# Kernel tuning notes

Measured on AMD Instinct MI355X. Metric: run time of the kernel, lower is better.

## Reference

```python
"""Hybrid decoder layer: conditioned macaron SwiGLU FFNs around a parallel-branch token mixer.

One layer (DEPTH layers in general), all mixers causal:
  h = x + 0.5 * gate1(c) * SwiGLU_1(adaLN_1(RMSNorm(x), c))
  u = adaLN_2(RMSNorm(h), c)
  [q_sb,k_sb,v_sb | q_dn,k_dn,v_dn,z_dn,b_dn,a_dn | r_sb,r_dn] = u @ W_in   (one combined projection)
  y_sb = Up_sb(StickBreakingAttention(QKNorm(q_sb), QKNorm(k_sb), v_sb))   (8 heads x 64)
  y_dn = Up_dn(GatedDeltaNet(conv+silu(q,k,v), beta, decay, out-gate z))     (4 heads x 128)
  h = h + gate2(c) * W_out(sigmoid(r_sb) * y_sb + sigmoid(r_dn) * y_dn)
  out = h + 0.5 * gate3(c) * SwiGLU_2(adaLN_3(RMSNorm(h), c))
Inputs: x (BATCH, SEQ, D_MODEL), c (BATCH, D_MODEL), per-layer weights stacked on a leading DEPTH axis.
Output: (BATCH, SEQ, D_MODEL).
"""
import jax, jax.numpy as jnp
from jax import lax
import numpy as np

D_MODEL = 1024
BATCH = 8
SEQ = 2048
DEPTH = 1

SB_HEADS = 8
SB_HEAD_DIM = 64
SB_BLOCK = 128
DN_HEADS = 4
DN_KEY_DIM = 128
DN_VALUE_DIM = 128
DN_CONV = 4
DN_CHUNK = 64
D_FF = 2816
N_MOD = 9
EPS = 1e-6

SB_W = SB_HEADS * SB_HEAD_DIM
DN_QK_W = DN_HEADS * DN_KEY_DIM
DN_V_W = DN_HEADS * DN_VALUE_DIM
IN_SPLITS = (SB_W, SB_W, SB_W, DN_QK_W, DN_QK_W, DN_V_W, DN_V_W, DN_HEADS, DN_HEADS, D_MODEL, D_MODEL)
IN_WIDTH = 3 * SB_W + 2 * DN_QK_W + 2 * DN_V_W + 2 * DN_HEADS + 2 * D_MODEL


def rms_norm(x, gain):
    xf = x.astype(jnp.float32)
    y = xf * lax.rsqrt(jnp.mean(xf * xf, axis=-1, keepdims=True) + EPS)
    return (y * gain.astype(jnp.float32)).astype(x.dtype)


def l2_norm(x):
    xf = x.astype(jnp.float32)
    return xf * lax.rsqrt(jnp.sum(xf * xf, axis=-1, keepdims=True) + EPS)


def modulate(x, shift, scale):
    return x * (1.0 + scale) + shift


def swiglu(u, w_in, w_out):
    a, b = jnp.split(u @ w_in, 2, axis=-1)
    return (jax.nn.silu(a) * b) @ w_out


def causal_depthwise_conv(x, w):
    k = w.shape[0]
    return lax.conv_general_dilated(
        x, w[:, None, :].astype(x.dtype), window_strides=(1,), padding=[(k - 1, 0)],
        dimension_numbers=("NWC", "WIO", "NWC"), feature_group_count=x.shape[-1])


def stick_breaking_attention(q, k, v):
    seq = q.shape[2]
    scale = SB_HEAD_DIM ** -0.5
    outs = []
    for blk in range(seq // SB_BLOCK):
        start = blk * SB_BLOCK
        end = start + SB_BLOCK
        qb = q[:, :, start:end]
        kb = k[:, :, :end]
        vb = v[:, :, :end]
        z = jnp.einsum("bhqd,bhkd->bhqk", qb, kb, preferred_element_type=jnp.float32) * scale
        t_pos = start + jnp.arange(SB_BLOCK)[:, None]
        s_pos = jnp.arange(end)[None, :]
        causal = s_pos < t_pos
        log_beta = jax.nn.log_sigmoid(z)
        log_keep = jnp.where(causal, jax.nn.log_sigmoid(-z), 0.0)
        later = lax.cumsum(log_keep, axis=3, reverse=True) - log_keep
        w = jnp.where(causal, jnp.exp(log_beta + later), 0.0)
        outs.append(jnp.einsum("bhqk,bhkd->bhqd", w.astype(v.dtype), vb))
    return jnp.concatenate(outs, axis=2)


def gated_delta_rule_chunked(q, k, v, g, beta):
    bsz, seq, nh, dk = q.shape
    dv = v.shape[-1]
    c = DN_CHUNK
    n = seq // c
    f32 = jnp.float32
    q = q.astype(f32) * (dk ** -0.5)
    chunk = lambda a: a.astype(f32).transpose(0, 2, 1, 3).reshape(bsz, nh, n, c, a.shape[-1])
    q, k, v = chunk(q), chunk(k), chunk(v)
    g = jnp.cumsum(g.astype(f32).transpose(0, 2, 1).reshape(bsz, nh, n, c), axis=-1)
    beta = beta.astype(f32).transpose(0, 2, 1).reshape(bsz, nh, n, c)
    kb = k * beta[..., None]
    vb = v * beta[..., None]
    incl = jnp.tril(jnp.ones((c, c), dtype=bool))
    strict = jnp.tril(jnp.ones((c, c), dtype=bool), -1)
    diff = g[..., :, None] - g[..., None, :]
    decay = jnp.where(incl, jnp.exp(jnp.where(incl, diff, 0.0)), 0.0)
    lower = jnp.where(strict, jnp.einsum("bhnid,bhnjd->bhnij", kb, k) * decay, 0.0)
    rhs = jnp.concatenate([vb, kb * jnp.exp(g)[..., None]], axis=-1)
    sol = lax.linalg.triangular_solve(lower, rhs, left_side=True, lower=True, unit_diagonal=True)
    u, w = sol[..., :dv], sol[..., dv:]
    a_qk = jnp.where(incl, jnp.einsum("bhnid,bhnjd->bhnij", q, k) * decay, 0.0)

    def step(state, inp):
        q_c, k_c, u_c, w_c, g_c, a_c = inp
        v_new = u_c - jnp.matmul(w_c, state)
        o = jnp.matmul(q_c * jnp.exp(g_c)[..., None], state) + jnp.matmul(a_c, v_new)
        g_last = g_c[..., -1]
        k_dec = k_c * jnp.exp(g_last[..., None] - g_c)[..., None]
        state = state * jnp.exp(g_last)[..., None, None] + jnp.einsum("bhcd,bhce->bhde", k_dec, v_new)
        return state, o

    xs = tuple(jnp.moveaxis(a, 2, 0) for a in (q, k, u, w, g, a_qk))
    state0 = jnp.zeros((bsz, nh, dk, dv), f32)
    _, o = lax.scan(step, state0, xs)
    o = jnp.moveaxis(o, 0, 2).reshape(bsz, nh, seq, dv)
    return o.transpose(0, 2, 1, 3)


def hybrid_mixer(u, w_in, g_q_sb, g_k_sb, w_conv, a_log, dt_bias, g_dn_out, w_up_sb, w_up_dn, w_out):
    bsz, seq, _ = u.shape
    offsets = [int(o) for o in np.cumsum(IN_SPLITS)[:-1]]
    (q_sb, k_sb, v_sb, q_dn, k_dn, v_dn, z_dn, b_dn, a_dn, r_sb, r_dn) = jnp.split(u @ w_in, offsets, axis=-1)

    to_heads = lambda t: t.reshape(bsz, seq, SB_HEADS, SB_HEAD_DIM)
    q_a = rms_norm(to_heads(q_sb), g_q_sb).transpose(0, 2, 1, 3)
    k_a = rms_norm(to_heads(k_sb), g_k_sb).transpose(0, 2, 1, 3)
    v_a = to_heads(v_sb).transpose(0, 2, 1, 3)
    y_sb = stick_breaking_attention(q_a, k_a, v_a)
    y_sb = y_sb.transpose(0, 2, 1, 3).reshape(bsz, seq, SB_W) @ w_up_sb

    qkv = jax.nn.silu(causal_depthwise_conv(jnp.concatenate([q_dn, k_dn, v_dn], axis=-1), w_conv))
    q_b, k_b, v_b = jnp.split(qkv, [DN_QK_W, 2 * DN_QK_W], axis=-1)
    q_b = l2_norm(q_b.reshape(bsz, seq, DN_HEADS, DN_KEY_DIM))
    k_b = l2_norm(k_b.reshape(bsz, seq, DN_HEADS, DN_KEY_DIM))
    v_b = v_b.reshape(bsz, seq, DN_HEADS, DN_VALUE_DIM)
    beta = jax.nn.sigmoid(b_dn.astype(jnp.float32))
    g = -jnp.exp(a_log.astype(jnp.float32)) * jax.nn.softplus(a_dn.astype(jnp.float32) + dt_bias.astype(jnp.float32))
    o = gated_delta_rule_chunked(q_b, k_b, v_b, g, beta)
    o = rms_norm(o, g_dn_out) * jax.nn.silu(z_dn.reshape(bsz, seq, DN_HEADS, DN_VALUE_DIM).astype(jnp.float32))
    y_dn = o.reshape(bsz, seq, DN_V_W).astype(u.dtype) @ w_up_dn

    merged = jax.nn.sigmoid(r_sb) * y_sb + jax.nn.sigmoid(r_dn) * y_dn
    return merged @ w_out


def setup_inputs(seed: int = 0) -> dict:
    key = jax.random.key(seed)
    ks = jax.random.split(key, 24)
    nrm = lambda k, shape, fan_in: jax.random.normal(k, shape, jnp.float32) * (fan_in ** -0.5)
    gain = lambda k, shape: 1.0 + 0.02 * jax.random.normal(k, shape, jnp.float32)
    dt = jnp.exp(jax.random.uniform(ks[14], (DEPTH, DN_HEADS), jnp.float32, np.log(1e-3), np.log(1e-1)))
    return {
        "x": jax.random.normal(ks[0], (BATCH, SEQ, D_MODEL), jnp.float32),
        "c": jax.random.normal(ks[1], (BATCH, D_MODEL), jnp.float32),
        "w_ada": nrm(ks[2], (DEPTH, D_MODEL, N_MOD * D_MODEL), D_MODEL),
        "b_ada": 0.02 * jax.random.normal(ks[3], (DEPTH, N_MOD * D_MODEL), jnp.float32),
        "g_ffn1": gain(ks[4], (DEPTH, D_MODEL)),
        "w_ffn1_in": nrm(ks[5], (DEPTH, D_MODEL, 2 * D_FF), D_MODEL),
        "w_ffn1_out": nrm(ks[6], (DEPTH, D_FF, D_MODEL), D_FF),
        "g_mix": gain(ks[7], (DEPTH, D_MODEL)),
        "w_in": nrm(ks[8], (DEPTH, D_MODEL, IN_WIDTH), D_MODEL),
        "g_q_sb": gain(ks[9], (DEPTH, SB_HEAD_DIM)),
        "g_k_sb": gain(ks[10], (DEPTH, SB_HEAD_DIM)),
        "w_conv": nrm(ks[11], (DEPTH, DN_CONV, 2 * DN_QK_W + DN_V_W), DN_CONV),
        "a_log": jnp.log(jax.random.uniform(ks[12], (DEPTH, DN_HEADS), jnp.float32, 1.0, 16.0)),
        "dt_bias": dt + jnp.log(-jnp.expm1(-dt)),
        "g_dn_out": gain(ks[13], (DEPTH, DN_VALUE_DIM)),
        "w_up_sb": nrm(ks[15], (DEPTH, SB_W, D_MODEL), SB_W),
        "w_up_dn": nrm(ks[16], (DEPTH, DN_V_W, D_MODEL), DN_V_W),
        "w_out": nrm(ks[17], (DEPTH, D_MODEL, D_MODEL), D_MODEL),
        "g_ffn2": gain(ks[18], (DEPTH, D_MODEL)),
        "w_ffn2_in": nrm(ks[19], (DEPTH, D_MODEL, 2 * D_FF), D_MODEL),
        "w_ffn2_out": nrm(ks[20], (DEPTH, D_FF, D_MODEL), D_FF),
    }


def reference(x, c, w_ada, b_ada, g_ffn1, w_ffn1_in, w_ffn1_out, g_mix, w_in, g_q_sb, g_k_sb, w_conv,
              a_log, dt_bias, g_dn_out, w_up_sb, w_up_dn, w_out, g_ffn2, w_ffn2_in, w_ffn2_out):
    h = x
    cond = jax.nn.silu(c)
    for l in range(DEPTH):
        mod = cond @ w_ada[l] + b_ada[l]
        sh1, sc1, gt1, sh2, sc2, gt2, sh3, sc3, gt3 = [m[:, None, :] for m in jnp.split(mod, N_MOD, axis=-1)]
        u = modulate(rms_norm(h, g_ffn1[l]), sh1, sc1)
        h = h + 0.5 * gt1 * swiglu(u, w_ffn1_in[l], w_ffn1_out[l])
        u = modulate(rms_norm(h, g_mix[l]), sh2, sc2)
        h = h + gt2 * hybrid_mixer(u, w_in[l], g_q_sb[l], g_k_sb[l], w_conv[l], a_log[l], dt_bias[l],
                                   g_dn_out[l], w_up_sb[l], w_up_dn[l], w_out[l])
        u = modulate(rms_norm(h, g_ffn2[l]), sh3, sc3)
        h = h + 0.5 * gt3 * swiglu(u, w_ffn2_in[l], w_ffn2_out[l])
    return h.astype(x.dtype)
```

## Files before the change

kernel.hip:

```cpp
#include <hip/hip_runtime.h>
#include <hip/hip_cooperative_groups.h>
#include <cstdio>
namespace cg = cooperative_groups;

#define LAS __attribute__((address_space(3)))
typedef unsigned short bf16_t;
typedef short bf16x8 __attribute__((ext_vector_type(8)));
typedef float f32x4 __attribute__((ext_vector_type(4)));
typedef unsigned u32x4 __attribute__((ext_vector_type(4)));
typedef unsigned u32x2 __attribute__((ext_vector_type(2)));
typedef float f32x16 __attribute__((ext_vector_type(16)));
typedef float f32x2 __attribute__((ext_vector_type(2)));
typedef __bf16 nbf16x2 __attribute__((ext_vector_type(2)));

constexpr int T = 16384, D = 1024, SEQ = 2048, NB = 8, FF = 2816, NIN = 5632, INW = 5640, NMOD = 9216;
constexpr int C_QSB = 0, C_KSB = 512, C_VSB = 1024, C_QDN = 1536, C_KDN = 2048, C_VDN = 2560, C_ZDN = 3072, C_RSB = 3584, C_RDN = 4608;
constexpr float EPS = 1e-6f;
constexpr int LDS_BYTES = 163840, BST_OFF = LDS_BYTES - 64;
constexpr size_t MiB = 1024 * 1024;
constexpr size_t WS_MOD = 0, WS_BG = 512 * 1024, WS_SS = 242 * MiB, WS_W = 2 * MiB;
constexpr size_t W_FFIN = WS_W, W_FFOUT = W_FFIN + (size_t)2 * FF * D * 2, W_IN = W_FFOUT + (size_t)D * FF * 2, W_UPSB = W_IN + (size_t)NIN * D * 2,
                 W_UPDN = W_UPSB + (size_t)D * 512 * 2, W_OUT = W_UPDN + (size_t)D * 512 * 2, W_END = W_OUT + (size_t)D * D * 2;
constexpr size_t WS_U = 34 * MiB, WS_P = 66 * MiB, WS_F2IN = 242 * MiB;
static_assert(W_END <= WS_U, "weights overflow");
// ... 341 lines not shown
}
__device__ __forceinline__ void ffn_weight_items(const float* w_in, const float* w_out, bf16_t* wt_in, bf16_t* wt_out, LAS float* scr, int gw, int ngw, int lane, int lo = 0, int NIT = 2816 + 1408) {
    gw += lo;
    float tv[32];
#define TR_LOAD(d_) do { _Pragma("unroll") for (int i = 0; i < 32; ++i) tv[i] = (d_).W[(size_t)((d_).k0 + 2 * i + (lane >> 5)) * (d_).ldw + (d_).s0 + (lane & 31)]; } while (0)
    if (gw < NIT) { const TrD d0_ = ffn_item_desc(w_in, w_out, wt_in, wt_out, gw); TR_LOAD(d0_); }
    for (int it = gw; it < NIT; it += ngw) {
        const TrD d = ffn_item_desc(w_in, w_out, wt_in, wt_out, it);
#pragma unroll
        for (int i = 0; i < 32; ++i) scr[(2 * i + (lane >> 5)) * 33 + (lane & 31)] = tv[i];
        LDS_WAIT();
        if (it + ngw < NIT) { const TrD dn = ffn_item_desc(w_in, w_out, wt_in, wt_out, it + ngw); TR_LOAD(dn); }
        const int c = lane & 7;
#pragma unroll
        for (int j = 0; j < 4; ++j) { const int n = (lane >> 3) + 8 * j; const LAS float* s_ = scr + (8 * c) * 33 + n;
            u32x4 o; o.x = pk2(s_[0 * 33], s_[1 * 33]); o.y = pk2(s_[2 * 33], s_[3 * 33]); o.z = pk2(s_[4 * 33], s_[5 * 33]); o.w = pk2(s_[6 * 33], s_[7 * 33]);
            *(u32x4*)(d.WT + (size_t)(d.d0 + n) * d.ldk + d.k0 + 8 * c) = o; }
        LDS_WAIT();
    }
#undef TR_LOAD
}
__device__ __forceinline__ void mixer_weight_items(const Params& p, LAS float* scr, int gw, int ngw, int lane) {
    unsigned char* ws = p.ws;
    for (int it = gw; it < 2816 + 256 + 256 + 512; it += ngw) {
        int r = it;
        if (r < 2816) { const int kb = r / 176, nb = r % 176, d0 = nb * 32, s0 = d0 < C_RSB ? d0 : d0 + 8; transpose_item(p.in[I_WIN], INW, s0, kb * 64, (bf16_t*)(ws + W_IN), D, d0, scr, lane); continue; } r -= 2816;
        if (r < 256) { const int kb = r / 32, nb = r % 32; transpose_item(p.in[I_WUPSB], D, nb * 32, kb * 64, (bf16_t*)(ws + W_UPSB), D, nb * 32, scr, lane); continue; } r -= 256;
        if (r < 256) { const int kb = r / 32, nb = r % 32; transpose_item(p.in[I_WUPDN], D, nb * 32, kb * 64, (bf16_t*)(ws + W_UPSB) + 512, D, nb * 32, scr, lane); continue; } r -= 256;
        { const int kb = r / 32, nb = r % 32; transpose_item(p.in[I_WOUT], D, nb * 32, kb * 64, (bf16_t*)(ws + W_OUT), D, nb * 32, scr, lane); }
    }
}
__device__ __forceinline__ void mod_item(const Params& p, LAS unsigned char* lds, int cb, int tid, int wave, int lane) {
    asm volatile("" : "+v"(tid), "+v"(lane));
    LAS float* sc = (LAS float*)lds; LAS float* red = (LAS float*)(lds + 32768);
    for (int i = tid; i < NB * D; i += 512) sc[i] = fsilu(p.in[I_C][i]);
    __syncthreads();
    const float* wa = p.in[I_WADA] + cb * 64 + lane;
    float acc[NB];
#pragma unroll
    for (int b = 0; b < NB; ++b) acc[b] = 0.f;
    for (int k = wave * 128; k < wave * 128 + 128; k += 32) {
        float w[32];
#pragma unroll
        for (int e = 0; e < 32; ++e) w[e] = wa[(size_t)(k + e) * NMOD];
#pragma unroll
        for (int b = 0; b < NB; ++b)
#pragma unroll
            for (int e4 = 0; e4 < 8; ++e4) { const f32x4 s = *(const LAS f32x4*)(sc + b * D + k + 4 * e4); acc[b] += s[0] * w[4 * e4] + s[1] * w[4 * e4 + 1] + s[2] * w[4 * e4 + 2] + s[3] * w[4 * e4 + 3]; }
    }
#pragma unroll
    for (int b = 0; b < NB; ++b) red[(wave * NB + b) * 64 + lane] = acc[b];
    __syncthreads();
    { const int b = tid >> 6; float s = p.in[I_BADA][cb * 64 + lane];
#pragma unroll
        for (int w = 0; w < 8; ++w) s += red[(w * NB + b) * 64 + lane];
        ((float*)(p.ws + WS_MOD))[b * NMOD + cb * 64 + lane] = s; }
    __syncthreads();
}

template <bool DN>
__device__ __forceinline__ void norm_mod_phase(const Params& p, LAS unsigned char* lds, const float* src, const float* gain, int midx, bf16_t* dst, int tid, int wave, int lane) {
    asm volatile("" : "+v"(tid), "+v"(lane));
    const float* mod = (const float*)(p.ws + WS_MOD);
    LAS float* wl = (LAS float*)lds;
    if (DN) { for (int i = tid; i < D * 8; i += 512) { const int k = i >> 3, j = i & 7; wl[8 * k + 4 * (k >> 2) + j] = p.in[I_WIN][(size_t)k * INW + C_RSB + j]; } __syncthreads(); }
    f32x4 g4[4];
#pragma unroll
    for (int j = 0; j < 4; ++j) g4[j] = ((const f32x4*)gain)[lane + 64 * j];
    const int rstep = gridDim.x * 8;
    f32x4 nv[4];
    { const int r0 = blockIdx.x * 8 + wave; const f32x4* xr = (const f32x4*)(src + (size_t)(r0 < T ? r0 : 0) * D) + lane;
#pragma unroll
      for (int j = 0; j < 4; ++j) nv[j] = xr[64 * j]; }
    for (int row = blockIdx.x * 8 + wave; row < T; row += rstep) {
        const int b = row >> 11;
        const f32x4* shp = (const f32x4*)(mod + (size_t)b * NMOD + midx * D) + lane; const f32x4* scp = shp + D / 4;
        f32x4 v[4], shv[4], scv[4]; float ss = 0.f;
#pragma unroll
        for (int j = 0; j < 4; ++j) { v[j] = nv[j]; shv[j] = shp[64 * j]; scv[j] = scp[64 * j]; }
        { const int rn = row + rstep < T ? row + rstep : row; const f32x4* xr = (const f32x4*)(src + (size_t)rn * D) + lane;
#pragma unroll
          for (int j = 0; j < 4; ++j) nv[j] = xr[64 * j]; }
#pragma unroll
        for (int j = 0; j < 4; ++j) ss += (v[j][0] * v[j][0] + v[j][1] * v[j][1]) + (v[j][2] * v[j][2] + v[j][3] * v[j][3]);
        const float rstd = 1.0f / sqrtf(wave_sum(ss) * (1.f / D) + EPS);
        u32x2* o8 = (u32x2*)(dst + (size_t)row * D) + lane;
        float dot[8];
        if (DN) {
#pragma unroll
            for (int e = 0; e < 8; ++e) dot[e] = 0.f; }
#pragma unroll
        for (int j = 0; j < 4; ++j) { const f32x4 sh = shv[j], sc = scv[j];
            const f32x4 uu = v[j] * rstd * g4[j] * (sc + 1.0f) + sh;
            u32x2 w; w.x = pk2(uu[0], uu[1]); w.y = pk2(uu[2], uu[3]); o8[64 * j] = w;
            if (DN) {
#pragma unroll
                for (int e = 0; e < 4; ++e) { const int k = 4 * lane + 256 * j + e; const LAS f32x4* wp = (const LAS f32x4*)(wl + 8 * k + 4 * (k >> 2)); const f32x4 w0 = wp[0], w1 = wp[1];
                    dot[0] += uu[e] * w0[0]; dot[1] += uu[e] * w0[1]; dot[2] += uu[e] * w0[2]; dot[3] += uu[e] * w0[3];
                    dot[4] += uu[e] * w1[0]; dot[5] += uu[e] * w1[1]; dot[6] += uu[e] * w1[2]; dot[7] += uu[e] * w1[3]; } } }
        if (DN) {
#pragma unroll
            for (int e = 0; e < 8; ++e) dot[e] = wave_sum(dot[e]);
            float mine = dot[0];
#pragma unroll
            for (int e = 1; e < 8; ++e) mine = (lane == e) ? dot[e] : mine;
            if (lane < 8) { float r;
                if (lane < 4) r = 1.0f / (1.0f + expf(-mine));
                else { const int hh = lane - 4; const float a = mine + p.in[I_DTBIAS][hh]; const float sp = a > 20.f ? a : log1pf(expf(a)); r = -expf(p.in[I_ALOG][hh]) * sp; }
                ((float*)(p.ws + WS_BG))[(size_t)row * 8 + lane] = r; } }
    }
    if (DN) __syncthreads();
}

__device__ __forceinline__ void dn_gate_phase(const Params& p, LAS unsigned char* lds, const bf16_t* u2, int tid, int wave, int lane) {
    asm volatile("" : "+v"(tid), "+v"(lane));
    LAS float* wl = (LAS float*)lds;
    for (int i = tid; i < D * 8; i += 512) { const int k = i >> 3, j = i & 7; wl[8 * k + 4 * (k >> 2) + j] = p.in[I_WIN][(size_t)k * INW + C_RSB + j]; }
    __syncthreads();
    const int rstep = gridDim.x * 8;
    u32x4 na, nb;
    { const int r0 = blockIdx.x * 8 + wave; const bf16_t* up = u2 + (size_t)(r0 < T ? r0 : 0) * D + 16 * lane; na = ((const u32x4*)up)[0]; nb = ((const u32x4*)up)[1]; }
    for (int row = blockIdx.x * 8 + wave; row < T; row += rstep) {
        const u32x4 ca = na, cb = nb;
        { const int rn = row + rstep < T ? row + rstep : row; const bf16_t* up = u2 + (size_t)rn * D + 16 * lane; na = ((const u32x4*)up)[0]; nb = ((const u32x4*)up)[1]; }
        const unsigned w8[8] = {ca.x, ca.y, ca.z, ca.w, cb.x, cb.y, cb.z, cb.w};
        float dot[8];
#pragma unroll
        for (int e = 0; e < 8; ++e) dot[e] = 0.f;
#pragma unroll
        for (int e = 0; e < 16; ++e) { const int k = 16 * lane + e; const LAS f32x4* wp = (const LAS f32x4*)(wl + 8 * k + 4 * (k >> 2)); const f32x4 w0 = wp[0], w1 = wp[1];
            const float uv = (e & 1) ? bf_hi(w8[e >> 1]) : bf_lo(w8[e >> 1]);
            dot[0] += uv * w0[0]; dot[1] += uv * w0[1]; dot[2] += uv * w0[2]; dot[3] += uv * w0[3]; dot[4] += uv * w1[0]; dot[5] += uv * w1[1]; dot[6] += uv * w1[2]; dot[7] += uv * w1[3]; }
#pragma unroll
        for (int e = 0; e < 8; ++e) dot[e] = wave_sum(dot[e]);
        float mine = dot[0];
#pragma unroll
        for (int e = 1; e < 8; ++e) mine = (lane == e) ? dot[e] : mine;
        if (lane < 8) { float r;
            if (lane < 4) r = 1.0f / (1.0f + expf(-mine));
            else { const int hh = lane - 4; const float a = mine + p.in[I_DTBIAS][hh]; const float sp = a > 20.f ? a : log1pf(expf(a)); r = -expf(p.in[I_ALOG][hh]) * sp; }
            ((float*)(p.ws + WS_BG))[(size_t)row * 8 + lane] = r; }
    }
    __syncthreads();
}
__device__ __forceinline__ void unpack16(const bf16_t* p, float* f) {
    const u32x4 a = ((const u32x4*)p)[0], b = ((const u32x4*)p)[1];
    f[0] = bf_lo(a.x); f[1] = bf_hi(a.x); f[2] = bf_lo(a.y); f[3] = bf_hi(a.y); f[4] = bf_lo(a.z); f[5] = bf_hi(a.z); f[6] = bf_lo(a.w); f[7] = bf_hi(a.w);
    f[8] = bf_lo(b.x); f[9] = bf_hi(b.x); f[10] = bf_lo(b.y); f[11] = bf_hi(b.y); f[12] = bf_lo(b.z); f[13] = bf_hi(b.z); f[14] = bf_lo(b.w); f[15] = bf_hi(b.w);
}
__device__ __forceinline__ void pack16(bf16_t* p, const float* f) {
    u32x4 a, b; a.x = pk2(f[0], f[1]); a.y = pk2(f[2], f[3]); a.z = pk2(f[4], f[5]); a.w = pk2(f[6], f[7]); b.x = pk2(f[8], f[9]); b.y = pk2(f[10], f[11]); b.z = pk2(f[12], f[13]); b.w = pk2(f[14], f[15]);
    ((u32x4*)p)[0] = a; ((u32x4*)p)[1] = b;
}
__device__ __forceinline__ void prep_phase(const Params& p, int wave, int lane) {
    asm volatile("" : "+v"(lane));
    bf16_t* P = (bf16_t*)(p.ws + WS_P); bf16_t* U = (bf16_t*)(p.ws + WS_U);
    const int ch = 16 * lane;
    float gsb[16], wcv[4][16];
    { const float* gp = (ch < 512 ? p.in[I_GQSB] : p.in[I_GKSB]) + (ch & 63); const float sc = ch < 512 ? 0.18033688011112042f : 1.0f;
#pragma unroll
        for (int e = 0; e < 16; ++e) gsb[e] = gp[e] * sc;
#pragma unroll
        for (int i = 0; i < 4; ++i)
#pragma unroll
            for (int e = 0; e < 16; ++e) wcv[i][e] = p.in[I_WCONV][i * 1536 + ch + e]; }
    for (int row = blockIdx.x * 8 + wave; row < T; row += gridDim.x * 8) {
        const int tl = row & (SEQ - 1);
        { bf16_t* qp = P + (size_t)row * NIN + ch; float f[16]; unpack16(qp, f); float ss = 0.f;
#pragma unroll
            for (int e = 0; e < 16; ++e) ss += f[e] * f[e];
            ss += __shfl_xor(ss, 1); ss += __shfl_xor(ss, 2);
            const float rstd = 1.0f / sqrtf(ss * (1.f / 64.f) + EPS);
#pragma unroll
            for (int e = 0; e < 16; ++e) f[e] = f[e] * rstd * gsb[e];
            pack16(qp, f); }
        { float y[16];
#pragma unroll
            for (int e = 0; e < 16; ++e) y[e] = 0.f;
#pragma unroll
            for (int i = 0; i < 4; ++i) { if (tl - 3 + i >= 0) { float f[16]; unpack16(P + (size_t)(row - 3 + i) * NIN + C_QDN + ch, f);
#pragma unroll
                    for (int e = 0; e < 16; ++e) y[e] += wcv[i][e] * f[e]; } }
            float ss = 0.f;
#pragma unroll
            for (int e = 0; e < 16; ++e) { y[e] = fsilu(y[e]); ss += y[e] * y[e]; }
            ss += __shfl_xor(ss, 1); ss += __shfl_xor(ss, 2); ss += __shfl_xor(ss, 4);
            const float sc = (1.0f / sqrtf(ss + EPS)) * (ch < 512 ? 0.08838834764831845f : 1.0f);
#pragma unroll
            for (int e = 0; e < 16; ++e) y[e] *= sc;
            pack16(U + (size_t)row * D + ch, y); }
    }
    bf16_t* Vt = (bf16_t*)(p.ws + WS_VT);
    for (int it = blockIdx.x * 8 + wave; it < T / 16; it += gridDim.x * 8) {
        const int row0 = it * 16, b = row0 >> 11, tl0 = row0 & (SEQ - 1), c8 = lane * 8, hd = c8 >> 6, d0 = c8 & 63;
        u32x4 w[16];
#pragma unroll
        for (int r = 0; r < 16; ++r) w[r] = *(const u32x4*)(P + (size_t)(row0 + r) * NIN + C_VSB + c8);
#pragma unroll
        for (int e = 0; e < 8; ++e) {
            unsigned o[8];
#pragma unroll
            for (int i = 0; i < 8; ++i) {
                const int p0 = 2 * i, p1 = 2 * i + 1;
                const int k0 = 8 * ((p0 >> 2) & 1) + 4 * (p0 >> 3) + (p0 & 3), k1 = 8 * ((p1 >> 2) & 1) + 4 * (p1 >> 3) + (p1 & 3);
                const unsigned a0 = w[k0][e >> 1], a1 = w[k1][e >> 1];
                const unsigned lo = (e & 1) ? (a0 >> 16) : (a0 & 0xffffu), hi = (e & 1) ? (a1 & 0xffff0000u) : (a1 << 16);
                o[i] = lo | hi; }
            bf16_t* dst = Vt + ((size_t)(b * 8 + hd) * 64 + d0 + e) * SEQ + tl0;
            ((u32x4*)dst)[0] = (u32x4){o[0], o[1], o[2], o[3]}; ((u32x4*)dst)[1] = (u32x4){o[4], o[5], o[6], o[7]}; }
    }
}

__device__ __forceinline__ float xlane32(float x, int hh) {
    const unsigned xi = __builtin_bit_cast(unsigned, x);
    const u32x2 r = __builtin_amdgcn_permlane32_swap(xi, xi, false, false);
    return __builtin_bit_cast(float, hh ? r.x : r.y);
}
template <bool DIAG>
__device__ __forceinline__ void attn_tile(const f32x16& z, const bf16x8 (&vc)[4], f32x16& o0, f32x16& o1, float& R, int ql, int hh) {
    float sg[16], m[16];
#pragma unroll
    for (int i = 0; i < 16; ++i) { const float e = __builtin_amdgcn_exp2f(fminf(-z[i], 80.0f)); float sig = __builtin_amdgcn_rcpf(1.0f + e); float mm = e * sig;
        if (DIAG) { const bool act = ((i & 3) + 8 * (i >> 2) + 4 * hh) < ql; sig = act ? sig : 0.f; mm = act ? mm : 1.0f; }
        sg[i] = sig; m[i] = mm; }
    float g[4], gp[4];
#pragma unroll
    for (int bq = 0; bq < 4; ++bq) { g[bq] = (m[4 * bq] * m[4 * bq + 1]) * (m[4 * bq + 2] * m[4 * bq + 3]); gp[bq] = xlane32(g[bq], hh); }
    float outer[4]; float tb = R;
#pragma unroll
    for (int bq = 3; bq >= 0; --bq) { outer[bq] = hh == 0 ? tb * gp[bq] : tb; tb *= g[bq] * gp[bq]; }
    R = tb;
    float w[16];
#pragma unroll
    for (int bq = 0; bq < 4; ++bq) { const float s3 = outer[bq], s2 = s3 * m[4 * bq + 3], s1 = s2 * m[4 * bq + 2], s0 = s1 * m[4 * bq + 1];
        w[4 * bq + 3] = sg[4 * bq + 3] * s3; w[4 * bq + 2] = sg[4 * bq + 2] * s2; w[4 * bq + 1] = sg[4 * bq + 1] * s1; w[4 * bq] = sg[4 * bq] * s0; }
    bf16x8 wf[2];
#pragma unroll
    for (int s2 = 0; s2 < 2; ++s2) { const u32x4 pw = {cpk2(w[8 * s2], w[8 * s2 + 1]), cpk2(w[8 * s2 + 2], w[8 * s2 + 3]), cpk2(w[8 * s2 + 4], w[8 * s2 + 5]), cpk2(w[8 * s2 + 6], w[8 * s2 + 7])}; wf[s2] = __builtin_bit_cast(bf16x8, pw); }
    o0 = __builtin_amdgcn_mfma_f32_32x32x16_bf16(vc[0], wf[0], o0, 0, 0, 0); o0 = __builtin_amdgcn_mfma_f32_32x32x16_bf16(vc[1], wf[1], o0, 0, 0, 0);
    o1 = __builtin_amdgcn_mfma_f32_32x32x16_bf16(vc[2], wf[0], o1, 0, 0, 0); o1 = __builtin_amdgcn_mfma_f32_32x32x16_bf16(vc[3], wf[1], o1, 0, 0, 0);
}
__device__ __forceinline__ void attn_item_mfma(bf16_t* P, const bf16_t* Vt, int bh, int qt, int lane) {
    asm volatile("" : "+v"(lane));
    const int b = bh >> 3, h = bh & 7, ql = lane & 31, hh = lane >> 5, q0 = qt * 32;
    bf16_t* qrow = P + (size_t)(b * SEQ + q0 + ql) * NIN + C_QSB + h * 64;
    bf16x8 qf[4];
#pragma unroll
    for (int s = 0; s < 4; ++s) qf[s] = *(const bf16x8*)(qrow + 16 * s + 8 * hh);
    f32x16 o0, o1;
#pragma unroll
    for (int i = 0; i < 16; ++i) { o0[i] = 0.f; o1[i] = 0.f; }
    float R = 1.0f;
    const bf16_t* kb = P + (size_t)(b * SEQ + ql) * NIN + C_KSB + h * 64 + 8 * hh;
    const bf16_t* vb = Vt + ((size_t)bh * 64 + ql) * SEQ + 8 * hh;
    bf16x8 kf[4], vf[4], vn[4];
#define AT_LOADK(k0_) do { _Pragma("unroll") for (int s = 0; s < 4; ++s) kf[s] = *(const bf16x8*)(kb + (size_t)(k0_) * NIN + 16 * s); } while (0)
#define AT_LOADV(dst, k0_) do { _Pragma("unroll") for (int j = 0; j < 4; ++j) dst[j] = *(const bf16x8*)(vb + (size_t)(j >> 1) * 32 * SEQ + (k0_) + 16 * (j & 1)); } while (0)
#define AT_QK(zz) do { _Pragma("unroll") for (int i = 0; i < 16; ++i) zz[i] = 0.f; _Pragma("unroll") for (int s = 0; s < 4; ++s) zz = __builtin_amdgcn_mfma_f32_32x32x16_bf16(kf[s], qf[s], zz, 0, 0, 0); } while (0)
    f32x16 zc, zn;
    AT_LOADK(q0); AT_LOADV(vf, q0);
    AT_QK(zc);
    { const int k1 = (qt > 0 ? qt - 1 : 0) * 32; AT_LOADK(k1); AT_LOADV(vn, k1); }
    { AT_QK(zn);
      const int k2 = (qt > 1 ? qt - 2 : 0) * 32; AT_LOADK(k2);
      attn_tile<true>(zc, vf, o0, o1, R, ql, hh);
      zc = zn;
#pragma unroll
      for (int j = 0; j < 4; ++j) vf[j] = vn[j];
      const int k1 = (qt > 1 ? qt - 2 : 0) * 32; AT_LOADV(vn, k1); }
#pragma unroll 1
    for (int kt = qt - 1; kt >= 0; --kt) {
        AT_QK(zn);
        const int k2 = (kt > 1 ? kt - 2 : 0) * 32; AT_LOADK(k2);
        attn_tile<false>(zc, vf, o0, o1, R, ql, hh);
        if (__builtin_amdgcn_ballot_w64(R != 0.0f) == 0ull) break;
        zc = zn;
#pragma unroll
        for (int j = 0; j < 4; ++j) vf[j] = vn[j];
        AT_LOADV(vn, k2);
    }
#undef AT_LOADK
#undef AT_LOADV
#undef AT_QK
#pragma unroll
    for (int bq = 0; bq < 4; ++bq) {
        u32x2 w0 = {cpk2(o0[4 * bq], o0[4 * bq + 1]), cpk2(o0[4 * bq + 2], o0[4 * bq + 3])}, w1 = {cpk2(o1[4 * bq], o1[4 * bq + 1]), cpk2(o1[4 * bq + 2], o1[4 * bq + 3])};
        *(u32x2*)(qrow + 8 * bq + 4 * hh) = w0; *(u32x2*)(qrow + 32 + 8 * bq + 4 * hh) = w1; }
}
__device__ __forceinline__ size_t slotU(size_t t0, int h, int colbase, int f) { return (t0 + (size_t)(f >> 7)) * D + colbase + h * 128 + (f & 127); }
__device__ __forceinline__ size_t slotP(size_t t0, int h, int colbase, int f) { return (t0 + (size_t)(f >> 7)) * NIN + colbase + h * 128 + (f & 127); }
__device__ __forceinline__ int permpos(int x) { const int k = x & 15; return (x & ~15) + 8 * ((k >> 2) & 1) + 4 * (k >> 3) + (k & 3); }
__device__ __forceinline__ int crow(int r, int hh) { return (r & 3) + 8 * (r >> 2) + 4 * hh; }
__device__ __forceinline__ bf16x8 pack8(const f32x16& x, int s2) {
    const u32x4 pw = {cpk2(x[8 * s2], x[8 * s2 + 1]), cpk2(x[8 * s2 + 2], x[8 * s2 + 3]), cpk2(x[8 * s2 + 4], x[8 * s2 + 5]), cpk2(x[8 * s2 + 6], x[8 * s2 + 7])};
    return __builtin_bit_cast(bf16x8, pw);
}
#define MFMA32(a, b, c) __builtin_amdgcn_mfma_f32_32x32x16_bf16((a), (b), (c), 0, 0, 0)
constexpr int PT = 72, PQ = 136, PL = 68, PB = 40;
constexpr int CP_GC = 0, CP_BT = 256, CP_LS = 1024, CP_TU = CP_LS + 64 * PL * 4, CP_TW = CP_TU + 64 * PT * 2, CP_KT = CP_TW + 64 * PT * 2, CP_VT = CP_KT + 128 * PT * 2,
              CP_QS = CP_VT + 128 * PT * 2, CP_KS = CP_QS + 64 * PQ * 2, CP_AQ = CP_KS + 64 * PQ * 2, CP_L21 = CP_AQ + 64 * PT * 2, CP_TCM = CP_L21 + 32 * PB * 2, CP_T22 = CP_TCM + 32 * PB * 2, CP_END = CP_T22 + 32 * PB * 2;
static_assert(CP_END <= 131072, "chunk prep LDS");
__device__ __forceinline__ void gdn_chunk_prep_phase(const Params& p, LAS unsigned char* lds, int tid, int wave, int lane) {
    bf16_t* P = (bf16_t*)(p.ws + WS_P); bf16_t* U = (bf16_t*)(p.ws + WS_U); const float* BG = (const float*)(p.ws + WS_BG);
    u32x4 ka, kb, qa, qb, xv[4][2]; float gx = 0.f, gbt = 0.f;
#define CP_LOAD(item_) do { const int bh_ = (item_) >> 5, n_ = (item_) & 31, b_ = bh_ >> 2, h_ = bh_ & 3; const size_t t0_ = (size_t)b_ * SEQ + n_ * 64; const int tok_ = tid >> 3, c16_ = (tid & 7) * 16; \
        ka = *(const u32x4*)(U + (t0_ + tok_) * D + 512 + h_ * 128 + c16_); kb = *(const u32x4*)(U + (t0_ + tok_) * D + 512 + h_ * 128 + c16_ + 8); \
        qa = *(const u32x4*)(U + (t0_ + tok_) * D + h_ * 128 + c16_); qb = *(const u32x4*)(U + (t0_ + tok_) * D + h_ * 128 + c16_ + 8); \
        _Pragma("unroll") for (int i = 0; i < 4; ++i) { const bool ok = n_ * 64 + tok_ - 3 + i >= 0; const bf16_t* vp = P + (t0_ + tok_ - 3 + i) * NIN + C_VDN + h_ * 128 + c16_; \
            xv[i][0] = ok ? *(const u32x4*)vp : (u32x4){0u, 0u, 0u, 0u}; xv[i][1] = ok ? *(const u32x4*)(vp + 8) : (u32x4){0u, 0u, 0u, 0u}; } \
        if (tid < 64) { gx = BG[(t0_ + tid) * 8 + 4 + h_]; gbt = BG[(t0_ + tid) * 8 + h_]; } } while (0)
    if ((int)blockIdx.x < 1024) CP_LOAD((int)blockIdx.x);
  for (int item = blockIdx.x; item < 1024; item += gridDim.x) {
    asm volatile("" : "+v"(tid), "+v"(lane));
    const int bh = item >> 5, n = item & 31, b = bh >> 2, h = bh & 3, ql = lane & 31, hh = lane >> 5;
    const size_t t0 = (size_t)b * SEQ + n * 64;
    LAS float* gcS = (LAS float*)(lds + CP_GC); LAS float* btS = (LAS float*)(lds + CP_BT);
    LAS float* LS = (LAS float*)(lds + CP_LS);
    LAS bf16_t* TuS = (LAS bf16_t*)(lds + CP_TU); LAS bf16_t* TwS = (LAS bf16_t*)(lds + CP_TW);
    LAS bf16_t* kT = (LAS bf16_t*)(lds + CP_KT); LAS bf16_t* vT = (LAS bf16_t*)(lds + CP_VT); LAS bf16_t* qS = (LAS bf16_t*)(lds + CP_QS); LAS bf16_t* kS = (LAS bf16_t*)(lds + CP_KS);
    LAS bf16_t* AQ = (LAS bf16_t*)(lds + CP_AQ); LAS bf16_t* L21b = (LAS bf16_t*)(lds + CP_L21); LAS bf16_t* Tcm = (LAS bf16_t*)(lds + CP_TCM); LAS bf16_t* T22r = (LAS bf16_t*)(lds + CP_T22);
// ... 221 lines not shown
              SC_MM4(vn[1], fb, sb); SC_RD4(fb, w1_ + SC_Q2 + 128);
              bf16x8 vb[4] = {pack8(vn[0], 0), pack8(vn[0], 1), pack8(vn[1], 0), pack8(vn[1], 1)};
              SC_MM4(oa[0], fa, sb); SC_RD4(fa, kd_);
              SC_MM4(oa[1], fb, sb); SC_RD4(fb, kd_ + 32 * SC_PK * 2);
#pragma unroll
              for (int rt = 0; rt < 4; ++rt)
#pragma unroll
                  for (int r = 0; r < 16; ++r) S[rt][r] *= egl;
              SC_MM4(S[0], fa, vb); SC_RD4(fa, kd_ + 64 * SC_PK * 2);
              SC_MM4(S[1], fb, vb); SC_RD4(fb, kd_ + 96 * SC_PK * 2);
              SC_MM4(S[2], fa, vb);
              SC_MM4(S[3], fb, vb); }
#undef SC_RD4
#undef SC_MM4
            __syncthreads();
#pragma unroll
            for (int jt = 0; jt < 2; ++jt)
#pragma unroll
                for (int r = 0; r < 16; ++r) oS[(32 * jt + crow(r, hh)) * SC_PW + col] = f2bf(oa[jt][r]);
            __syncthreads();
        }
    }
}
__device__ __forceinline__ void gdn_finalize_phase(const Params& p, int wave, int lane) {
    asm volatile("" : "+v"(lane));
    bf16_t* P = (bf16_t*)(p.ws + WS_P);
    const int c0 = (lane & 15) * 8;
    float gg[8];
#pragma unroll
    for (int e = 0; e < 8; ++e) gg[e] = p.in[I_GDNOUT][c0 + e];
    for (int row = blockIdx.x * 8 + wave; row < T; row += gridDim.x * 8) {
        bf16_t* op = P + (size_t)row * NIN + C_VDN + lane * 8; const bf16_t* zp = P + (size_t)row * NIN + C_ZDN + lane * 8;
        const u32x4 ow = *(const u32x4*)op, zw = *(const u32x4*)zp;
        const float o[8] = {bf_lo(ow.x), bf_hi(ow.x), bf_lo(ow.y), bf_hi(ow.y), bf_lo(ow.z), bf_hi(ow.z), bf_lo(ow.w), bf_hi(ow.w)};
        const float z[8] = {bf_lo(zw.x), bf_hi(zw.x), bf_lo(zw.y), bf_hi(zw.y), bf_lo(zw.z), bf_hi(zw.z), bf_lo(zw.w), bf_hi(zw.w)};
        float ss = 0.f;
#pragma unroll
        for (int e = 0; e < 8; ++e) ss += o[e] * o[e];
        ss += __shfl_xor(ss, 1); ss += __shfl_xor(ss, 2); ss += __shfl_xor(ss, 4); ss += __shfl_xor(ss, 8);
        const float rstd = 1.0f / sqrtf(ss * (1.f / 128.f) + EPS);
        float r[8];
#pragma unroll
        for (int e = 0; e < 8; ++e) r[e] = o[e] * rstd * gg[e] * fsilu(z[e]);
        u32x4 w; w.x = pk2(r[0], r[1]); w.y = pk2(r[2], r[3]); w.z = pk2(r[4], r[5]); w.w = pk2(r[6], r[7]);
        *(u32x4*)op = w;
    }
}

#define XB_TMO      128
#define XB_XCNT(j)  (256  + 64 * (j))
#define XB_XSUB(j)  (1280 + 64 * (j))
#define XB_XGEN(j)  (2304 + 64 * (j))
#define XB_TOP      3328
#define XB_TOPGEN   3392
#define XCD_BAR_WORDS 3456
#define XB_SPIN_CAP (1u << 18)
__device__ __forceinline__ unsigned xb_ld(unsigned* p)              { return __hip_atomic_load(p, __ATOMIC_RELAXED, __HIP_MEMORY_SCOPE_AGENT); }
__device__ __forceinline__ unsigned xb_add(unsigned* p, unsigned v) { return __hip_atomic_fetch_add(p, v, __ATOMIC_RELAXED, __HIP_MEMORY_SCOPE_AGENT); }
__device__ __forceinline__ unsigned xb_xcc_id() { return (unsigned)__builtin_amdgcn_s_getreg((3 << 11) | 20) & 0xFu; }
#define XB_SPIN(cond, bar) do { unsigned _sp = 0; while (cond) { __builtin_amdgcn_s_sleep(1); \
    if ((++_sp & 255u) == 0u) { if (xb_ld(&(bar)[XB_TMO])) break; if (_sp > XB_SPIN_CAP) { atomicAdd(&(bar)[XB_TMO], 1u); break; } } } } while (0)
struct XcdBarrier { unsigned* bar; unsigned x; volatile LAS unsigned* st; };
__device__ __forceinline__ XcdBarrier xcd_barrier_post(unsigned* bar, volatile LAS unsigned* st) {
    XcdBarrier b; b.bar = bar; b.x = xb_xcc_id(); b.st = st;
    if (threadIdx.x == 0) (void)xb_add(&bar[XB_XCNT(b.x)], 1u);
    return b;
}
__device__ __forceinline__ void xcd_barrier_complete(unsigned* bar, unsigned x, unsigned& nloc, unsigned& nx) {
    const unsigned G = gridDim.x * gridDim.y * gridDim.z;
    unsigned sum, cnt, mine, sp = 0u;
    for (;;) {
        sum = 0u; cnt = 0u; mine = 0u;
#pragma unroll
        for (unsigned j = 0; j < 16; ++j) { const unsigned c = xb_ld(&bar[XB_XCNT(j)]); sum += c; cnt += (c > 0u) ? 1u : 0u; mine = (j == x) ? c : mine; }
        if (sum == G) break;
        __builtin_amdgcn_s_sleep(1);
        if ((++sp & 255u) == 0u) { if (xb_ld(&bar[XB_TMO])) break; if (sp > XB_SPIN_CAP) { atomicAdd(&bar[XB_TMO], 1u); break; } }
    }
    nloc = mine > 0u ? mine : 1u; nx = cnt > 0u ? cnt : 1u;
}
__device__ __forceinline__ void xcd_barrier(const XcdBarrier& b) {
    asm volatile("s_waitcnt vmcnt(0)" ::: "memory");
    __syncthreads();
    if (threadIdx.x == 0) {
        unsigned* bar = b.bar;
        __builtin_amdgcn_s_waitcnt(0);
        unsigned nloc = b.st[0], nx = b.st[1];
        if (nloc == 0u) { xcd_barrier_complete(bar, b.x, nloc, nx); b.st[0] = nloc; b.st[1] = nx; }
        const unsigned old = xb_add(&bar[XB_XSUB(b.x)], 1u);
        const unsigned gen = old / nloc;
        if (old + 1u == (gen + 1u) * nloc) {
            __builtin_amdgcn_fence(__ATOMIC_RELEASE, "agent");
            asm volatile("s_waitcnt vmcnt(0)" ::: "memory");
            const unsigned og = xb_add(&bar[XB_TOP], 1u);
            const unsigned tg = og / nx;
            if (og + 1u == (tg + 1u) * nx) xb_add(&bar[XB_TOPGEN], 1u);
            else XB_SPIN(xb_ld(&bar[XB_TOPGEN]) == tg, bar);
            __builtin_amdgcn_fence(__ATOMIC_ACQUIRE, "agent");
            xb_add(&bar[XB_XGEN(b.x)], 1u);
            asm volatile("s_waitcnt vmcnt(0)" ::: "memory");
        } else {
            XB_SPIN(xb_ld(&bar[XB_XGEN(b.x)]) == gen, bar);
            __builtin_amdgcn_fence(__ATOMIC_ACQUIRE, "agent");
            asm volatile("s_waitcnt vmcnt(0)" ::: "memory");
        }
    }
    __syncthreads();
}

#ifndef PHMASK
#define PHMASK 0xFFFF
#endif
#define PH(n) ((PHMASK >> (n)) & 1)
#ifndef PROBE
#define PROBE 0
#endif
#define REP(g) for (int _rep = 0; _rep < ((PROBE == (g)) ? 2 : 1); ++_rep)
__global__ void __launch_bounds__(512, 2) fwd_megakernel(Params p) {
    extern __shared__ __attribute__((aligned(16))) unsigned char lds_raw[];
    LAS unsigned char* lds = (LAS unsigned char*)lds_raw;
    cg::grid_group grid = cg::this_grid();
    const int tid = threadIdx.x, lane = tid & 63, wave = __builtin_amdgcn_readfirstlane(tid >> 6);
    const int G = gridDim.x, gw = wave * G + blockIdx.x, ngw = G * 8;
    unsigned char* ws = p.ws;
    bf16_t* U = (bf16_t*)(ws + WS_U); bf16_t* P = (bf16_t*)(ws + WS_P);
    const float* mod = (const float*)(ws + WS_MOD);
    LAS float* scr = (LAS float*)(lds + wave * 16384);

    unsigned* barw = (unsigned*)(ws + WS_BAR);
    volatile LAS unsigned* bst = (volatile LAS unsigned*)(lds + BST_OFF);
    if (tid < 2) bst[tid] = 0u;
    __syncthreads();
    if (p.ws == nullptr) grid.sync();
    const XcdBarrier xbar = xcd_barrier_post(barw, bst);
    REP(1) { if (PH(0)) for (int it = blockIdx.x; it < NMOD / 64; it += G) mod_item(p, lds, it, tid, wave, lane);
    { const int nmod = NMOD / 64;
      if (PH(0)) { if (G >= nmod + 64) { if ((int)blockIdx.x >= nmod) ffn_weight_items(p.in[I_WFFN1IN], p.in[I_WFFN1OUT], (bf16_t*)(ws + W_FFIN), (bf16_t*)(ws + W_FFOUT), scr, wave * (G - nmod) + ((int)blockIdx.x - nmod), (G - nmod) * 8, lane); }
                   else ffn_weight_items(p.in[I_WFFN1IN], p.in[I_WFFN1OUT], (bf16_t*)(ws + W_FFIN), (bf16_t*)(ws + W_FFOUT), scr, gw, ngw, lane); } }
    __syncthreads(); }
    xcd_barrier(xbar);
    if (PROBE == 3) for (int i = 0; i < 16; ++i) xcd_barrier(xbar);
    REP(1) if (PH(1)) norm_mod_phase<false>(p, lds, p.in[I_X], p.in[I_GFFN1], 0, U, tid, wave, lane);
    xcd_barrier(xbar);
    REP(2) if (PH(2)) run_gemm(lds, U, D, (const bf16_t*)(ws + W_FFIN), 2 * FF, D, EpiSwiGLU{P, FF});
    { const int nfull = (64 * 22) % G, nidle = nfull ? G - nfull : G;
      const int ib = nfull ? (int)blockIdx.x - nfull : (int)blockIdx.x;
      if (PH(0) && ib >= 0) mixer_weight_items(p, scr, wave * nidle + ib, nidle * 8, lane); }
    xcd_barrier(xbar);
    const bool fusedn = (G == 256);
    unsigned* xslot = (unsigned*)(ws + WS_XSLOT); unsigned* xcnt = (unsigned*)(ws + WS_XCNT);
    if (fusedn) { if (PH(3)) run_gemm(lds, P, FF, (const bf16_t*)(ws + W_FFOUT), D, FF, EpiResidNorm{p.in[I_X], p.out, mod + 2 * D, p.in[I_GMIX], mod + 3 * D, U, xslot, xcnt, 0.5f, 0}); }
    else { REP(2) if (PH(3)) run_gemm(lds, P, FF, (const bf16_t*)(ws + W_FFOUT), D, FF, EpiResid{p.in[I_X], p.out, mod + 2 * D, 0.5f}); }
    xcd_barrier(xbar);
    if (fusedn) { if (PH(4)) dn_gate_phase(p, lds, U, tid, wave, lane); }
    else { REP(1) if (PH(4)) norm_mod_phase<true>(p, lds, p.out, p.in[I_GMIX], 3, U, tid, wave, lane); }
    xcd_barrier(xbar);
    REP(2) if (PH(5)) run_gemm(lds, U, D, (const bf16_t*)(ws + W_IN), NIN, D, EpiBf16{P, NIN});
    { const int nfull = (64 * 22) % G, nidle = nfull ? G - nfull : G; const int ib = nfull ? (int)blockIdx.x - nfull : (int)blockIdx.x;
      if (PH(12) && ib >= 0) ffn_weight_items(p.in[I_WFFN2IN], p.in[I_WFFN2OUT], (bf16_t*)(ws + WS_F2IN), (bf16_t*)(ws + W_FFOUT), scr, wave * nidle + ib, nidle * 8, lane, 0, 2816); }
    xcd_barrier(xbar);
    if (PH(6)) prep_phase(p, wave, lane);
    xcd_barrier(xbar);
    if (PH(7)) gdn_chunk_prep_phase(p, lds, tid, wave, lane);
    xcd_barrier(xbar);
    if (PH(15)) for (int it = blockIdx.x; it < 32; it += G) gdn_scan_block(p, lds, it, tid, wave, lane);
    if (PH(8)) {
        const unsigned x0 = xb_xcc_id() & 7u;
        for (unsigned dx = 0; dx < 8u; ++dx) { const unsigned x = (x0 + dx) & 7u; unsigned* ctr = (unsigned*)(ws + WS_CTR) + 64 * x;
            for (;;) { unsigned idx = 0; if (lane == 0) idx = atomicAdd(ctr, 1u); idx = __builtin_amdgcn_readfirstlane(idx);
                if (idx >= 512u) break;
                attn_item_mfma(P, (const bf16_t*)(ws + WS_VT), (int)(8u * x + (idx & 7u)), 63 - (int)(idx >> 3), lane); } } }
    xcd_barrier(xbar);
    if (PH(9)) gdn_finalize_phase(p, wave, lane);
    xcd_barrier(xbar);
    if (PH(10)) run_gemm(lds, P + C_QSB, NIN, (const bf16_t*)(ws + W_UPSB), D, 1024, EpiGateFused{P + C_RSB, P + C_RDN, U}, 8, (C_VDN - C_QSB) * 2 - 8 * 128);
    xcd_barrier(xbar);
    if (fusedn) { if (PH(11)) run_gemm(lds, U, D, (const bf16_t*)(ws + W_OUT), D, D, EpiResidNorm{p.out, p.out, mod + 5 * D, p.in[I_GFFN2], mod + 6 * D, U, xslot + 64 * 256 * 4, xcnt + 64 * 64, 1.0f, 0}); }
    else { if (PH(11)) run_gemm(lds, U, D, (const bf16_t*)(ws + W_OUT), D, D, EpiResid{p.out, p.out, mod + 5 * D, 1.0f}); }
    xcd_barrier(xbar);
    if (!fusedn) { REP(1) if (PH(12)) norm_mod_phase<false>(p, lds, p.out, p.in[I_GFFN2], 6, U, tid, wave, lane); }
    __syncthreads();
    if (PH(12)) ffn_weight_items(p.in[I_WFFN2IN], p.in[I_WFFN2OUT], (bf16_t*)(ws + WS_F2IN), (bf16_t*)(ws + W_FFOUT), scr, gw, ngw, lane, 2816, 2816 + 1408);
    xcd_barrier(xbar);
    REP(2) if (PH(13)) run_gemm(lds, U, D, (const bf16_t*)(ws + WS_F2IN), 2 * FF, D, EpiSwiGLU{P, FF});
    xcd_barrier(xbar);
    if (PH(14)) run_gemm(lds, P, FF, (const bf16_t*)(ws + W_FFOUT), D, FF, EpiResid{p.out, p.out, mod + 8 * D, 0.5f});
}

extern "C" void kernel_launch(void* const* d_in, const int* in_sizes, int n_in, void* d_out, int out_size, void* d_ws, size_t ws_size, hipStream_t stream) {
    static int grid_blocks = 0;
    if (!grid_blocks) {
        int dev = 0, cus = 0, per_cu = 0;
        (void)hipGetDevice(&dev);
        (void)hipDeviceGetAttribute(&cus, hipDeviceAttributeMultiprocessorCount, dev);
        (void)hipFuncSetAttribute((const void*)fwd_megakernel, hipFuncAttributeMaxDynamicSharedMemorySize, LDS_BYTES);
        (void)hipOccupancyMaxActiveBlocksPerMultiprocessor(&per_cu, (const void*)fwd_megakernel, 512, LDS_BYTES);
        if (per_cu < 1) { fprintf(stderr, "occupancy query says %d blocks/CU\n", per_cu); per_cu = 1; }
        grid_blocks = cus;
    }
    Params p{};
    for (int i = 0; i < N_IN; ++i) p.in[i] = (const float*)d_in[i];
    p.out = (float*)d_out; p.ws = (unsigned char*)d_ws;
    static_assert(WS_BAR + XCD_BAR_WORDS * 4 <= WS_XCNT, "control words");
    (void)hipMemsetAsync((char*)d_ws + WS_CTR, 0, WS_ZEND - WS_CTR, stream);
    void* args[] = {&p};
    hipError_t e = hipLaunchCooperativeKernel((const void*)fwd_megakernel, dim3(grid_blocks), dim3(512), args, LDS_BYTES, stream);
    if (e != hipSuccess) fprintf(stderr, "cooperative launch failed: %s (grid %d)\n", hipGetErrorString(e), grid_blocks);
}
```

Before: 1.163 ms.

## Fold DeltaNet gate phase into prep phase and drop two grid barriers

When the fused-norm path is active (grid of 256 blocks), the separate beta/decay gate phase and its grid-wide barrier are removed. The dot products of the normalized input against the 8 gate columns of W_in now run inside prep_phase, with those weight columns staged in LDS. The second half of the FFN2 weight conversion moves to after the up-projection GEMM, so the barrier after the out-projection residual phase is also removed. This cuts two cross-XCD barriers at the cost of a longer prep phase and an LDS staging step per block.

```diff
diff --git a/kernel.hip b/kernel.hip
--- a/kernel.hip
+++ b/kernel.hip
@@ -517,9 +517,11 @@
     u32x4 a, b; a.x = pk2(f[0], f[1]); a.y = pk2(f[2], f[3]); a.z = pk2(f[4], f[5]); a.w = pk2(f[6], f[7]); b.x = pk2(f[8], f[9]); b.y = pk2(f[10], f[11]); b.z = pk2(f[12], f[13]); b.w = pk2(f[14], f[15]);
     ((u32x4*)p)[0] = a; ((u32x4*)p)[1] = b;
 }
-__device__ __forceinline__ void prep_phase(const Params& p, int wave, int lane) {
-    asm volatile("" : "+v"(lane));
+__device__ __forceinline__ void prep_phase(const Params& p, LAS unsigned char* lds, bool dn, int tid, int wave, int lane) {
+    asm volatile("" : "+v"(lane), "+v"(tid));
     bf16_t* P = (bf16_t*)(p.ws + WS_P); bf16_t* U = (bf16_t*)(p.ws + WS_U);
+    LAS float* wl = (LAS float*)lds;
+    if (dn) { for (int i = tid; i < D * 8; i += 512) { const int k = i >> 3, j = i & 7; wl[8 * k + 4 * (k >> 2) + j] = p.in[I_WIN][(size_t)k * INW + C_RSB + j]; } __syncthreads(); }
     const int ch = 16 * lane;
     float gsb[16], wcv[4][16];
     { const float* gp = (ch < 512 ? p.in[I_GQSB] : p.in[I_GKSB]) + (ch & 63); const float sc = ch < 512 ? 0.18033688011112042f : 1.0f;
@@ -531,6 +533,25 @@
             for (int e = 0; e < 16; ++e) wcv[i][e] = p.in[I_WCONV][i * 1536 + ch + e]; }
     for (int row = blockIdx.x * 8 + wave; row < T; row += gridDim.x * 8) {
         const int tl = row & (SEQ - 1);
+        if (dn) {
+            const u32x4 ca = *(const u32x4*)(U + (size_t)row * D + ch), cb = *(const u32x4*)(U + (size_t)row * D + ch + 8);
+            const unsigned w8[8] = {ca.x, ca.y, ca.z, ca.w, cb.x, cb.y, cb.z, cb.w};
+            float dot[8];
+#pragma unroll
+            for (int e = 0; e < 8; ++e) dot[e] = 0.f;
+#pragma unroll
+            for (int e = 0; e < 16; ++e) { const int k = ch + e; const LAS f32x4* wp = (const LAS f32x4*)(wl + 8 * k + 4 * (k >> 2)); const f32x4 w0 = wp[0], w1 = wp[1];
+                const float uv = (e & 1) ? bf_hi(w8[e >> 1]) : bf_lo(w8[e >> 1]);
+                dot[0] += uv * w0[0]; dot[1] += uv * w0[1]; dot[2] += uv * w0[2]; dot[3] += uv * w0[3]; dot[4] += uv * w1[0]; dot[5] += uv * w1[1]; dot[6] += uv * w1[2]; dot[7] += uv * w1[3]; }
+#pragma unroll
+            for (int e = 0; e < 8; ++e) dot[e] = wave_sum(dot[e]);
+            float mine = dot[0];
+#pragma unroll
+            for (int e = 1; e < 8; ++e) mine = (lane == e) ? dot[e] : mine;
+            if (lane < 8) { float r;
+                if (lane < 4) r = 1.0f / (1.0f + expf(-mine));
+                else { const int hh = lane - 4; const float a = mine + p.in[I_DTBIAS][hh]; const float sp = a > 20.f ? a : log1pf(expf(a)); r = -expf(p.in[I_ALOG][hh]) * sp; }
+                ((float*)(p.ws + WS_BG))[(size_t)row * 8 + lane] = r; } }
         { bf16_t* qp = P + (size_t)row * NIN + ch; float f[16]; unpack16(qp, f); float ss = 0.f;
 #pragma unroll
             for (int e = 0; e < 16; ++e) ss += f[e] * f[e];
@@ -1058,14 +1079,12 @@
     if (fusedn) { if (PH(3)) run_gemm(lds, P, FF, (const bf16_t*)(ws + W_FFOUT), D, FF, EpiResidNorm{p.in[I_X], p.out, mod + 2 * D, p.in[I_GMIX], mod + 3 * D, U, xslot, xcnt, 0.5f, 0}); }
     else { REP(2) if (PH(3)) run_gemm(lds, P, FF, (const bf16_t*)(ws + W_FFOUT), D, FF, EpiResid{p.in[I_X], p.out, mod + 2 * D, 0.5f}); }
     xcd_barrier(xbar);
-    if (fusedn) { if (PH(4)) dn_gate_phase(p, lds, U, tid, wave, lane); }
-    else { REP(1) if (PH(4)) norm_mod_phase<true>(p, lds, p.out, p.in[I_GMIX], 3, U, tid, wave, lane); }
-    xcd_barrier(xbar);
+    if (!fusedn) { REP(1) if (PH(4)) norm_mod_phase<true>(p, lds, p.out, p.in[I_GMIX], 3, U, tid, wave, lane); xcd_barrier(xbar); }
     REP(2) if (PH(5)) run_gemm(lds, U, D, (const bf16_t*)(ws + W_IN), NIN, D, EpiBf16{P, NIN});
     { const int nfull = (64 * 22) % G, nidle = nfull ? G - nfull : G; const int ib = nfull ? (int)blockIdx.x - nfull : (int)blockIdx.x;
       if (PH(12) && ib >= 0) ffn_weight_items(p.in[I_WFFN2IN], p.in[I_WFFN2OUT], (bf16_t*)(ws + WS_F2IN), (bf16_t*)(ws + W_FFOUT), scr, wave * nidle + ib, nidle * 8, lane, 0, 2816); }
     xcd_barrier(xbar);
-    if (PH(6)) prep_phase(p, wave, lane);
+    if (PH(6)) prep_phase(p, lds, fusedn, tid, wave, lane);
     xcd_barrier(xbar);
     if (PH(7)) gdn_chunk_prep_phase(p, lds, tid, wave, lane);
     xcd_barrier(xbar);
@@ -1080,14 +1099,15 @@
     if (PH(9)) gdn_finalize_phase(p, wave, lane);
     xcd_barrier(xbar);
     if (PH(10)) run_gemm(lds, P + C_QSB, NIN, (const bf16_t*)(ws + W_UPSB), D, 1024, EpiGateFused{P + C_RSB, P + C_RDN, U}, 8, (C_VDN - C_QSB) * 2 - 8 * 128);
+    if (fusedn && PH(12)) ffn_weight_items(p.in[I_WFFN2IN], p.in[I_WFFN2OUT], (bf16_t*)(ws + WS_F2IN), (bf16_t*)(ws + W_FFOUT), scr, gw, ngw, lane, 2816, 2816 + 1408);
     xcd_barrier(xbar);
     if (fusedn) { if (PH(11)) run_gemm(lds, U, D, (const bf16_t*)(ws + W_OUT), D, D, EpiResidNorm{p.out, p.out, mod + 5 * D, p.in[I_GFFN2], mod + 6 * D, U, xslot + 64 * 256 * 4, xcnt + 64 * 64, 1.0f, 0}); }
     else { if (PH(11)) run_gemm(lds, U, D, (const bf16_t*)(ws + W_OUT), D, D, EpiResid{p.out, p.out, mod + 5 * D, 1.0f}); }
     xcd_barrier(xbar);
-    if (!fusedn) { REP(1) if (PH(12)) norm_mod_phase<false>(p, lds, p.out, p.in[I_GFFN2], 6, U, tid, wave, lane); }
-    __syncthreads();
-    if (PH(12)) ffn_weight_items(p.in[I_WFFN2IN], p.in[I_WFFN2OUT], (bf16_t*)(ws + WS_F2IN), (bf16_t*)(ws + W_FFOUT), scr, gw, ngw, lane, 2816, 2816 + 1408);
-    xcd_barrier(xbar);
+    if (!fusedn) { REP(1) if (PH(12)) norm_mod_phase<false>(p, lds, p.out, p.in[I_GFFN2], 6, U, tid, wave, lane);
+        __syncthreads();
+        if (PH(12)) ffn_weight_items(p.in[I_WFFN2IN], p.in[I_WFFN2OUT], (bf16_t*)(ws + WS_F2IN), (bf16_t*)(ws + W_FFOUT), scr, gw, ngw, lane, 2816, 2816 + 1408);
+        xcd_barrier(xbar); }
     REP(2) if (PH(13)) run_gemm(lds, U, D, (const bf16_t*)(ws + WS_F2IN), 2 * FF, D, EpiSwiGLU{P, FF});
     xcd_barrier(xbar);
     if (PH(14)) run_gemm(lds, P, FF, (const bf16_t*)(ws + W_FFOUT), D, FF, EpiResid{p.out, p.out, mod + 8 * D, 0.5f});
```

New measurement: 1.154 ms. About the same (-0.8%).
